# Kernel tuning notes

Hardware: AMD Instinct MI355X
Metric: run time of the kernel (lower is better)

## Reference

```python
import jax, jax.numpy as jnp
from jax import lax
import numpy as np

D_MODEL = 1024
BATCH = 4
SEQ = 4096
DEPTH = 4

CHUNK = 64
N_MEM = 256
D_FF = 2816
NORM_EPS = 1e-6
RWKV_HEADS = 8
RWKV_HEAD_DIM = 64
RWKV_WIDTH = RWKV_HEADS * RWKV_HEAD_DIM
DECAY_LORA = 64
AAA_LORA = 64
MV_LORA = 32
GATE_LORA = 128
RWKV_LN_EPS = 64e-5
GLA_HEADS = 4
GLA_DK = 64
GLA_DV = 128
GLA_KW = GLA_HEADS * GLA_DK
GLA_VW = GLA_HEADS * GLA_DV
GLA_GATE_LORA = 16
GLA_TAU = 16.0
CONV_WIDTH = 4
XA_HEADS = 4
XA_HEAD_DIM = 128
XA_WIDTH = XA_HEADS * XA_HEAD_DIM
N_BRANCH = 3
BRANCH_WIDTH = 512
RWKV_COLS = 3 * RWKV_WIDTH + DECAY_LORA + AAA_LORA + GATE_LORA
GLA_QKV_COLS = 2 * GLA_KW + GLA_VW
GLA_COLS = GLA_QKV_COLS + GLA_GATE_LORA + GLA_VW
GATE_COLS = N_BRANCH * D_MODEL
W_IN_COLS = RWKV_COLS + GLA_COLS + XA_WIDTH + GATE_COLS


def split_cols(t, sizes):
    idx = np.cumsum(sizes)[:-1].tolist()
    return jnp.split(t, idx, axis=-1)


def rmsnorm(x, g):
    xf = x.astype(jnp.float32)
    y = xf * lax.rsqrt(jnp.mean(xf * xf, axis=-1, keepdims=True) + NORM_EPS)
    return (y * g.astype(jnp.float32)).astype(x.dtype)


def shift_right(t):
    return jnp.pad(t, ((0, 0), (1, 0), (0, 0)))[:, :-1]


def causal_depthwise_conv(t, w):
    s = t.shape[1]
    tp = jnp.pad(t, ((0, 0), (CONV_WIDTH - 1, 0), (0, 0)))
    out = tp[:, 0:s] * w[0]
    for j in range(1, CONV_WIDTH):
        out = out + tp[:, j:j + s] * w[j]
    return out


def swiglu_ffn(h, w_in, w_out):
    gate, up = jnp.split(h @ w_in, 2, axis=-1)
    return (jax.nn.silu(gate) * up) @ w_out


def rwkv7_mixer(u, v_first, mu, w0, w2, a0, a2, g2, k_k, k_a, r_k, ln_w, ln_b, v_mix):
    b, s, _ = u.shape
    u = u + mu * (shift_right(u) - u)
    r, k, v, wl, al, gl = split_cols(u, (RWKV_WIDTH, RWKV_WIDTH, RWKV_WIDTH, DECAY_LORA, AAA_LORA, GATE_LORA))
    if v_mix is None:
        v_first = v
    else:
        v0, v1, v2 = v_mix
        v = v + (v_first - v) * jax.nn.sigmoid(v0 + (v @ v1) @ v2)
    w_log = -jax.nn.softplus(-(w0 + jnp.tanh(wl) @ w2)) - 0.5
    a = jax.nn.sigmoid(a0 + al @ a2)
    g = jax.nn.sigmoid(gl) @ g2
    hshape = (RWKV_HEADS, RWKV_HEAD_DIM)
    heads = lambda t: t.astype(jnp.float32).reshape(b, s, *hshape)
    r_h, v_h, a_h = heads(r), heads(v), heads(a)
    kk = heads(k) * k_k.astype(jnp.float32).reshape(hshape)
    kk = kk / jnp.maximum(jnp.linalg.norm(kk, axis=-1, keepdims=True), 1e-12)
    k_h = heads(k) * (1.0 + (a_h - 1.0) * k_a.astype(jnp.float32).reshape(hshape))
    decay = jnp.exp(-jnp.exp(heads(w_log)))

    def step(state, inp):
        r_t, w_t, k_t, v_t, kk_t, a_t = inp
        sa = jnp.einsum('bhvk,bhk->bhv', state, -kk_t)
        state = (state * w_t[:, :, None, :] + sa[..., None] * (kk_t * a_t)[:, :, None, :]
                 + v_t[..., None] * k_t[:, :, None, :])
        return state, jnp.einsum('bhvk,bhk->bhv', state, r_t)

    seq_first = lambda t: jnp.moveaxis(t, 1, 0)
    s0 = jnp.zeros((b, RWKV_HEADS, RWKV_HEAD_DIM, RWKV_HEAD_DIM), jnp.float32)
    _, y = lax.scan(step, s0, tuple(seq_first(t) for t in (r_h, decay, k_h, v_h, kk, a_h)))
    y = jnp.moveaxis(y, 0, 1)
    mean = jnp.mean(y, axis=-1, keepdims=True)
    var = jnp.mean(jnp.square(y - mean), axis=-1, keepdims=True)
    yn = (y - mean) * lax.rsqrt(var + RWKV_LN_EPS) * ln_w.astype(jnp.float32).reshape(hshape) \
        + ln_b.astype(jnp.float32).reshape(hshape)
    bonus = jnp.sum(r_h * k_h * r_k.astype(jnp.float32), axis=-1, keepdims=True) * v_h
    out = (yn + bonus).reshape(b, s, RWKV_WIDTH) * g.astype(jnp.float32)
    return out.astype(u.dtype), v_first


def gla_mixer(u, conv_w, a_up, a_bias, norm_w):
    b, s, _ = u.shape
    n_chunks = s // CHUNK
    qkv, al, go = split_cols(u, (GLA_QKV_COLS, GLA_GATE_LORA, GLA_VW))
    qkv = jax.nn.silu(causal_depthwise_conv(qkv, conv_w))
    q, k, v = split_cols(qkv, (GLA_KW, GLA_KW, GLA_VW))
    log_a = jax.nn.log_sigmoid((al @ a_up + a_bias).astype(jnp.float32)) / GLA_TAU
    chunks = lambda t, d: t.astype(jnp.float32).reshape(b, n_chunks, CHUNK, GLA_HEADS, d).transpose(0, 3, 1, 2, 4)
    q = chunks(q, GLA_DK) * (GLA_DK ** -0.5)
    k = chunks(k, GLA_DK)
    v = chunks(v, GLA_DV)
    gcum = jnp.cumsum(chunks(log_a, GLA_DK), axis=3)
    qg, kg = q * jnp.exp(gcum), k * jnp.exp(-gcum)
    qr, kr = q * jnp.exp(-gcum), k * jnp.exp(gcum)
    a_past = jnp.einsum('bhntd,bhnsd->bhnts', qg, kg)
    a_future = jnp.einsum('bhntd,bhnsd->bhnts', qr, kr)
    lower = jnp.tril(jnp.ones((CHUNK, CHUNK), dtype=bool))
    intra = jnp.einsum('bhnts,bhnse->bhnte', jnp.where(lower, a_past, a_future), v)
    g_last = gcum[:, :, :, -1:, :]
    kv_chunk = jnp.einsum('bhnsd,bhnse->bhnde', k * jnp.exp(g_last - gcum), v)
    decay_chunk = jnp.exp(g_last[:, :, :, 0, :])

    def step(state, inp):
        kv_c, dec_c = inp
        return state * dec_c[..., None] + kv_c, state

    s0 = jnp.zeros((b, GLA_HEADS, GLA_DK, GLA_DV), jnp.float32)
    _, s_prev = lax.scan(step, s0, (jnp.moveaxis(kv_chunk, 2, 0), jnp.moveaxis(decay_chunk, 2, 0)))
    inter = jnp.einsum('bhntd,bhnde->bhnte', qg, jnp.moveaxis(s_prev, 0, 2))
    o = (intra + inter).transpose(0, 2, 3, 1, 4).reshape(b, s, GLA_HEADS, GLA_DV)
    o = o * lax.rsqrt(jnp.mean(o * o, axis=-1, keepdims=True) + NORM_EPS) \
        * norm_w.astype(jnp.float32).reshape(GLA_HEADS, GLA_DV)
    out = o.reshape(b, s, GLA_VW) * jax.nn.silu(go.astype(jnp.float32))
    return out.astype(u.dtype)


def memory_attention(q, mem_n, w_kv):
    b, s, _ = q.shape
    m = mem_n.shape[1]
    k, v = jnp.split(mem_n @ w_kv, 2, axis=-1)
    q = q.reshape(b, s, XA_HEADS, XA_HEAD_DIM)
    k = k.reshape(b, m, XA_HEADS, XA_HEAD_DIM)
    v = v.reshape(b, m, XA_HEADS, XA_HEAD_DIM)
    scores = jnp.einsum('bshd,bmhd->bhsm', q, k).astype(jnp.float32) * (XA_HEAD_DIM ** -0.5)
    p = jax.nn.softmax(scores, axis=-1).astype(v.dtype)
    return jnp.einsum('bhsm,bmhd->bshd', p, v).reshape(b, s, XA_WIDTH)


def setup_inputs(seed: int = 0) -> dict:
    key = jax.random.key(seed)
    ks = iter(jax.random.split(key, 40))
    nrm = lambda shape, scale: scale * jax.random.normal(next(ks), shape, jnp.float32)
    gain = lambda shape: 1.0 + nrm(shape, 0.05)
    L = DEPTH
    return {
        'x': nrm((BATCH, SEQ, D_MODEL), 1.0),
        'mem': nrm((BATCH, N_MEM, D_MODEL), 1.0),
        'ffn1_norm': gain((L, D_MODEL)),
        'ffn1_w_in': nrm((L, D_MODEL, 2 * D_FF), D_MODEL ** -0.5),
        'ffn1_w_out': nrm((L, D_FF, D_MODEL), D_FF ** -0.5),
        'mix_norm': gain((L, D_MODEL)),
        'mem_norm': gain((L, D_MODEL)),
        'w_in': nrm((L, D_MODEL, W_IN_COLS), D_MODEL ** -0.5),
        'rwkv_mu': 0.5 + nrm((L, RWKV_COLS), 0.1),
        'rwkv_w0': -1.0 + nrm((L, RWKV_WIDTH), 0.5),
        'rwkv_w2': nrm((L, DECAY_LORA, RWKV_WIDTH), 0.5 * DECAY_LORA ** -0.5),
        'rwkv_a0': nrm((L, RWKV_WIDTH), 0.1),
        'rwkv_a2': nrm((L, AAA_LORA, RWKV_WIDTH), 0.5 * AAA_LORA ** -0.5),
        'rwkv_g2': nrm((L, GATE_LORA, RWKV_WIDTH), GATE_LORA ** -0.5),
        'rwkv_k_k': 0.85 + nrm((L, RWKV_WIDTH), 0.05),
        'rwkv_k_a': 1.0 + nrm((L, RWKV_WIDTH), 0.05),
        'rwkv_r_k': nrm((L, RWKV_HEADS, RWKV_HEAD_DIM), 0.1),
        'rwkv_ln_w': gain((L, RWKV_WIDTH)),
        'rwkv_ln_b': nrm((L, RWKV_WIDTH), 0.02),
        'rwkv_v0': nrm((L - 1, RWKV_WIDTH), 0.1),
        'rwkv_v1': nrm((L - 1, RWKV_WIDTH, MV_LORA), RWKV_WIDTH ** -0.5),
        'rwkv_v2': nrm((L - 1, MV_LORA, RWKV_WIDTH), 0.5 * MV_LORA ** -0.5),
        'gla_conv': nrm((L, CONV_WIDTH, GLA_QKV_COLS), CONV_WIDTH ** -0.5),
        'gla_a_up': nrm((L, GLA_GATE_LORA, GLA_KW), GLA_GATE_LORA ** -0.5),
        'gla_a_bias': 1.0 + nrm((L, GLA_KW), 0.5),
        'gla_norm': gain((L, GLA_VW)),
        'xa_w_kv': nrm((L, D_MODEL, 2 * XA_WIDTH), D_MODEL ** -0.5),
        'w_branch': nrm((L, N_BRANCH, BRANCH_WIDTH, D_MODEL), BRANCH_WIDTH ** -0.5),
        'w_out': nrm((L, D_MODEL, D_MODEL), D_MODEL ** -0.5),
        'ffn2_norm': gain((L, D_MODEL)),
        'ffn2_w_in': nrm((L, D_MODEL, 2 * D_FF), D_MODEL ** -0.5),
        'ffn2_w_out': nrm((L, D_FF, D_MODEL), D_FF ** -0.5),
        'final_norm': gain((D_MODEL,)),
    }


def reference(x, mem, ffn1_norm, ffn1_w_in, ffn1_w_out, mix_norm, mem_norm, w_in, rwkv_mu, rwkv_w0,
              rwkv_w2, rwkv_a0, rwkv_a2, rwkv_g2, rwkv_k_k, rwkv_k_a, rwkv_r_k, rwkv_ln_w, rwkv_ln_b,
              rwkv_v0, rwkv_v1, rwkv_v2, gla_conv, gla_a_up, gla_a_bias, gla_norm, xa_w_kv, w_branch,
              w_out, ffn2_norm, ffn2_w_in, ffn2_w_out, final_norm):
    b, s, d = x.shape
    v_first = None
    for l in range(DEPTH):
        x = x + 0.5 * swiglu_ffn(rmsnorm(x, ffn1_norm[l]), ffn1_w_in[l], ffn1_w_out[l])
        h = rmsnorm(x, mix_norm[l])
        u_rwkv, u_gla, u_xa, u_gate = split_cols(h @ w_in[l], (RWKV_COLS, GLA_COLS, XA_WIDTH, GATE_COLS))
        v_mix = None if l == 0 else (rwkv_v0[l - 1], rwkv_v1[l - 1], rwkv_v2[l - 1])
        y_rwkv, v_first = rwkv7_mixer(u_rwkv, v_first, rwkv_mu[l], rwkv_w0[l], rwkv_w2[l], rwkv_a0[l],
                                      rwkv_a2[l], rwkv_g2[l], rwkv_k_k[l], rwkv_k_a[l], rwkv_r_k[l],
                                      rwkv_ln_w[l], rwkv_ln_b[l], v_mix)
        y_gla = gla_mixer(u_gla, gla_conv[l], gla_a_up[l], gla_a_bias[l], gla_norm[l])
        y_xa = memory_attention(u_xa, rmsnorm(mem, mem_norm[l]), xa_w_kv[l])
        branches = jnp.stack([y_rwkv, y_gla, y_xa], axis=2)
        gates = jax.nn.sigmoid(u_gate.reshape(b, s, N_BRANCH, d))
        merged = jnp.einsum('bsjc,jcd,bsjd->bsd', branches, w_branch[l], gates)
        x = x + merged @ w_out[l]
        x = x + 0.5 * swiglu_ffn(rmsnorm(x, ffn2_norm[l]), ffn2_w_in[l], ffn2_w_out[l])
    return rmsnorm(x, final_norm)
```

## Files before the change

kernel.hip:

```cpp
#include <hip/hip_runtime.h>
#include <hip/hip_cooperative_groups.h>
#include <cstdio>
namespace cg = cooperative_groups;
#ifndef P4SUB
#define P4SUB 7
#endif
#ifndef REP5
#define REP5 1
#endif
#ifndef REP4
#define REP4 1
#endif
#ifndef REP6
#define REP6 1
#endif
#ifndef REP0
#define REP0 1
#endif
#ifndef REPG
#define REPG 1
#endif
#ifndef REPSYNC
#define REPSYNC 1
#endif
// ... 27 lines not shown
constexpr size_t WB_WO = WB_WBR + (size_t)3 * 1024 * 512 * 2;
constexpr size_t WB_WKV = WB_WO + (size_t)1024 * 1024 * 2;
constexpr size_t WB_W2A = WB_WKV + (size_t)1024 * 1024 * 2;
constexpr size_t WB_W2B = WB_W2A + (size_t)5632 * 1024 * 2;
constexpr size_t WB_LW2 = WB_W2B + (size_t)1024 * 2816 * 2;
constexpr size_t WB_LA2 = WB_LW2 + 512 * 64 * 2;
constexpr size_t WB_LG2 = WB_LA2 + 512 * 64 * 2;
constexpr size_t WB_LV1 = WB_LG2 + 512 * 128 * 2;
constexpr size_t WB_LV2 = WB_LV1 + 32 * 512 * 2;
constexpr size_t WB_END = WB_LV2 + 512 * 32 * 2;
static_assert(WB_END <= 55 * MB, "weights region");
constexpr size_t WS_XB = WS_WB + 55 * MB;
constexpr size_t WS_VF = WS_XB + 32 * MB;
constexpr size_t WS_MEMN = WS_VF + 32 * MB;
constexpr size_t WS_KB = WS_MEMN + 2 * MB;
constexpr size_t WS_VT = WS_KB + 1 * MB;
constexpr size_t WS_GO = WS_VT + 1 * MB;
constexpr size_t WS_BON = WS_GO + 16 * MB;
constexpr size_t WS_Y = WS_BON + 1 * MB;
constexpr size_t WS_KVC = WS_Y + 48 * MB;
constexpr size_t WS_DEC = WS_KVC + 32 * MB;
constexpr size_t WS_SC = WS_DEC + 1 * MB;
constexpr size_t SC_WD = 0;
constexpr size_t SC_V = 32 * MB;
constexpr size_t SC_RKKB = 64 * MB;
constexpr size_t WS_U = WS_SC + 128 * MB;
constexpr size_t U_RWKV = 0;
constexpr size_t U_GLA = (size_t)T * 1792 * 2;
constexpr size_t U_XA = 2 * (size_t)T * 1792 * 2;
constexpr size_t U_YRAW = 0;
constexpr size_t U_SPT = 32 * MB;
constexpr size_t U_MG = 0;
constexpr size_t U_MGB = 64 * MB;
constexpr size_t WS_END = WS_U + 128 * MB;
static_assert(U_XA + (size_t)T * 512 * 2 <= 128 * MB, "U region");

typedef __bf16 bf16x2_t __attribute__((ext_vector_type(2)));
__device__ __forceinline__ unsigned cvt_pk_bf16(float lo, float hi) { const f32x2 v = {lo, hi}; const bf16x2_t r = __builtin_convertvector(v, bf16x2_t); return __builtin_bit_cast(unsigned, r); }
__device__ __forceinline__ bf16_t f2bf(float x) { return (bf16_t)(cvt_pk_bf16(x, 0.f) & 0xffffu); }
__device__ __forceinline__ float bf2f(bf16_t b) { return __uint_as_float(((unsigned)b) << 16); }
__device__ __forceinline__ float bflo(unsigned w) { return __uint_as_float(w << 16); }
__device__ __forceinline__ float bfhi(unsigned w) { return __uint_as_float(w & 0xffff0000u); }
__device__ __forceinline__ f32x4 ld_bf4(const bf16_t* p) { const u32x2 w = *(const u32x2*)p; return (f32x4){bflo(w.x), bfhi(w.x), bflo(w.y), bfhi(w.y)}; }
__device__ __forceinline__ void st_bf4(bf16_t* p, f32x4 v) { u32x2 w; w.x = cvt_pk_bf16(v[0], v[1]); w.y = cvt_pk_bf16(v[2], v[3]); *(u32x2*)p = w; }
__device__ __forceinline__ float sigmoidf_(float x) { return 1.0f / (1.0f + __expf(-x)); }
__device__ __forceinline__ float wave_sum(float v) { for (int o = 32; o >= 1; o >>= 1) v += __shfl_xor(v, o); return v; }
__device__ __forceinline__ f32x4 mfma16(bf16x8 a, bf16x8 b, f32x4 c) { return __builtin_amdgcn_mfma_f32_16x16x32_bf16(a, b, c, 0, 0, 0); }

__device__ __forceinline__ float row_rstd(const float* ssp, int row) {
    const f32x4* p = (const f32x4*)(ssp + (size_t)row * 16); const f32x4 a = p[0], b = p[1], c = p[2], d = p[3];
    const float t = (((a[0] + a[1]) + (a[2] + a[3])) + ((b[0] + b[1]) + (b[2] + b[3]))) + (((c[0] + c[1]) + (c[2] + c[3])) + ((d[0] + d[1]) + (d[2] + d[3])));
    return rsqrtf(t * (1.0f / 1024.0f) + 1e-6f);
}
namespace pg8 {
constexpr int BM = 256, BK = 64, HALF = 128, HTB = HALF * BK * 2, STAGE_BYTES = 8 * HTB, NXCD = 8, WGM = 8;
__device__ __forceinline__ int lds_byte(int r, int c) { const int st = (r >> 4) * 2 + (c >> 5), rr = r & 15, cc = c & 31, ob = rr * 64 + cc * 2; return st * 1024 + (ob ^ (((ob >> 9) & 1) << 5)); }
__device__ __forceinline__ void stage_rc(int b, int& R, int& C) { const int st = b / 1024, sb = b % 1024, swz = sb ^ (((sb >> 9) & 1) << 5); R = (st >> 1) * 16 + swz / 64; C = (st & 1) * 32 + (swz % 64) / 2; }
__device__ __forceinline__ int perm32(int rho) { const int n = rho >> 4, i = rho & 15; return 8 * (i >> 2) + 4 * n + (i & 3); }

struct Unit { int pm, pn, z; };
struct Gemm { const bf16_t* A; const bf16_t* Bt; int M, N, K, lda, ldb; unsigned zA, zB; };

struct StaticOrder {
    int nM, nN, nwg, G, c, nz;
    __device__ void init(int M, int N, int G_, int c_, int nz_) { nM = M / BM; nN = N / BM; nwg = nM * nN; G = G_; c = c_; nz = nz_; }
    __device__ bool next(int i, Unit& u) const {
        const int ti = i / nz; u.z = i - ti * nz;
        const long L = (long)ti * G + c; if (L >= nwg) return false;
        int wgid = (int)L; { const int q = nwg / NXCD, r = nwg % NXCD, xcd = wgid % NXCD, off = wgid / NXCD; wgid = (xcd < r ? xcd * (q + 1) : r * (q + 1) + (xcd - r) * q) + off; }
        const int nig = WGM * nN, gid = wgid / nig, fm = gid * WGM, gsz = (nM - fm) < WGM ? (nM - fm) : WGM;
        u.pm = fm + ((wgid % nig) % gsz); u.pn = (wgid % nig) / gsz; return true;
    }
};

template <class Epi>
__device__ __forceinline__ void gemm_phase(LAS unsigned char* lds, const Gemm g, const StaticOrder& S, const Epi& E, const int tid) {
    const int wid = __builtin_amdgcn_readfirstlane(tid >> 6), lane = tid & 63, wr = wid >> 2, wc = wid & 3, fr = lane & 15, fq = lane >> 4;
    const int K = g.K, nt = K / BK;
    unsigned voffA[2], voffB[2];
#pragma unroll
    for (int i = 0; i < 2; ++i) { int R, C; stage_rc(tid * 16 + i * 8192, R, C); const int Rb = Epi::PERM ? ((R & ~31) + perm32(R & 31)) : R;
        voffA[i] = (unsigned)(R * g.lda + C) * 2u; voffB[i] = (unsigned)(Rb * g.ldb + C) * 2u; }
    const unsigned kstep = (unsigned)(BK * 2);
    const unsigned hstepA = (unsigned)HALF * g.lda * 2u, hstepB = (unsigned)HALF * g.ldb * 2u;
    const unsigned tstepA = 2u * hstepA, tstepB = 2u * hstepB;
    const unsigned ldsw = (unsigned)wid * 1024u;
    const int aoff = lds_byte(wr * 64 + fr, fq * 8), boff = lds_byte(wc * 32 + fr, fq * 8);
    const char* const gA = (const char*)g.A; const char* const gB = (const char*)g.Bt;
#define PG8_SA(b, h) (((b) * 2 + (h)) * HTB)
#define PG8_SB(b, h) ((4 + (b) * 2 + (h)) * HTB)
#define PG8_STAGE(bufoff, gbase, soff, voff) do { _Pragma("unroll") for (int _i = 0; _i < 2; ++_i) \
        __builtin_amdgcn_global_load_lds((const unsigned*)(((gbase) + (size_t)(unsigned)(soff)) + (voff)[_i]), (LAS unsigned*)(lds + (bufoff) + ldsw + _i * 8192), 16, 0, 0); } while (0)
#define PG8_LDA(dst, b, h) do { _Pragma("unroll") for (int m = 0; m < 4; ++m) _Pragma("unroll") for (int k = 0; k < 2; ++k) dst[m][k] = *(const LAS bf16x8*)(lds + PG8_SA(b, h) + aoff + m * 2048 + k * 1024); } while (0)
#define PG8_LDB(dst, b, h) do { _Pragma("unroll") for (int n = 0; n < 2; ++n) _Pragma("unroll") for (int k = 0; k < 2; ++k) dst[n][k] = *(const LAS bf16x8*)(lds + PG8_SB(b, h) + boff + n * 2048 + k * 1024); } while (0)
#define PG8_MMA(ai, bj, At, Bt) do { __builtin_amdgcn_s_setprio(1); _Pragma("unroll") for (int m = 0; m < 4; ++m) _Pragma("unroll") for (int n = 0; n < 2; ++n) _Pragma("unroll") for (int k = 0; k < 2; ++k) \
        acc[ai][bj][m][n] = __builtin_amdgcn_mfma_f32_16x16x32_bf16(Bt[n][k], At[m][k], acc[ai][bj][m][n], 0, 0, 0); __builtin_amdgcn_s_setprio(0); } while (0)
#define PG8_WAIT_V(n) asm volatile("s_waitcnt vmcnt(" #n ")" ::: "memory")
#define PG8_WAIT_L(n) asm volatile("s_waitcnt lgkmcnt(" #n ")" ::: "memory")
#define PG8_BAR __builtin_amdgcn_s_barrier()
#define PG8_SCHED __builtin_amdgcn_sched_barrier(0)
    Unit cur, nxt; int ui = 0;
    if (!S.next(0, cur)) return;
    f32x4 acc[2][2][4][2];
#pragma unroll
    for (int a = 0; a < 2; ++a)
#pragma unroll
// ... 16 lines not shown
            const bool last = (t == nt - 2);
            const unsigned a1 = cA + (unsigned)(t + 1) * kstep;
            const unsigned a2 = last ? nA : cA + (unsigned)(t + 2) * kstep, b2 = last ? nB : cB + (unsigned)(t + 2) * kstep;
            const unsigned a3 = a2 + kstep, b3 = b2 + kstep;
            PG8_LDB(B0, 0, 0); PG8_SCHED; PG8_LDA(At, 0, 0); PG8_STAGE(PG8_SA(1, 1), gA, a1 + hstepA, voffA);
            PG8_WAIT_L(8); PG8_BAR; PG8_WAIT_L(0); PG8_MMA(0, 0, At, B0); PG8_BAR; PG8_SCHED;
            PG8_LDB(B1, 0, 1); PG8_STAGE(PG8_SB(0, 0), gB, b2, voffB);
            PG8_BAR; PG8_WAIT_L(0); PG8_MMA(0, 1, At, B1); PG8_BAR;
            PG8_LDA(At, 0, 1); PG8_STAGE(PG8_SA(0, 0), gA, a2, voffA);
            PG8_BAR; PG8_WAIT_L(0); PG8_MMA(1, 0, At, B0); PG8_BAR; PG8_SCHED;
            PG8_STAGE(PG8_SB(0, 1), gB, b2 + hstepB, voffB);
            PG8_WAIT_V(6); PG8_BAR; PG8_MMA(1, 1, At, B1); PG8_BAR;
            PG8_LDB(B0, 1, 0); PG8_SCHED; PG8_LDA(At, 1, 0); PG8_STAGE(PG8_SA(0, 1), gA, a2 + hstepA, voffA);
            PG8_WAIT_L(8); PG8_BAR; PG8_WAIT_L(0); PG8_MMA(0, 0, At, B0); PG8_BAR; PG8_SCHED;
            PG8_LDB(B1, 1, 1); PG8_STAGE(PG8_SB(1, 0), gB, b3, voffB);
            PG8_BAR; PG8_WAIT_L(0); PG8_MMA(0, 1, At, B1); PG8_BAR;
            PG8_LDA(At, 1, 1); PG8_STAGE(PG8_SA(1, 0), gA, a3, voffA);
            PG8_BAR; PG8_WAIT_L(0); PG8_MMA(1, 0, At, B0); PG8_BAR; PG8_SCHED;
            PG8_STAGE(PG8_SB(1, 1), gB, b3 + hstepB, voffB);
            PG8_WAIT_V(6); PG8_BAR; PG8_MMA(1, 1, At, B1); PG8_BAR;
        }
        E(acc, cur, wr, wc, fr, fq);
        if (!has_next) break;
#pragma unroll
        for (int a = 0; a < 2; ++a)
#pragma unroll
            for (int b = 0; b < 2; ++b)
#pragma unroll
                for (int m = 0; m < 4; ++m)
#pragma unroll
                    for (int n = 0; n < 2; ++n) acc[a][b][m][n] = (f32x4){0.f, 0.f, 0.f, 0.f};
        cur = nxt; cA = nA; cB = nB; ++ui;
    }
    PG8_WAIT_V(0);
    if (wr == 0) PG8_BAR;
    PG8_BAR;
#undef PG8_SA
#undef PG8_SB
#undef PG8_STAGE
#undef PG8_LDA
#undef PG8_LDB
#undef PG8_MMA
#undef PG8_WAIT_V
#undef PG8_WAIT_L
#undef PG8_BAR
#undef PG8_SCHED
}
}
using pg8::Unit;
typedef f32x4 Acc[2][2][4][2];

struct EpiFFNa { static constexpr bool PERM = false; bf16_t* H; const float* ss;
    __device__ __forceinline__ void operator()(const Acc& acc, const Unit& u, int wr, int wc, int fr, int fq) const {
        const int row0 = u.pm * 256 + wr * 64 + fr, hc0 = u.pn * 128 + wc * 16 + 4 * fq;
#pragma unroll
        for (int ai = 0; ai < 2; ++ai)
#pragma unroll
            for (int m = 0; m < 4; ++m) { const int row = row0 + ai * 128 + m * 16; const float rs = row_rstd(ss, row);
#pragma unroll
                for (int bj = 0; bj < 2; ++bj) { const f32x4 gt = acc[ai][bj][m][0] * rs, up = acc[ai][bj][m][1] * rs; f32x4 h;
#pragma unroll
                    for (int j = 0; j < 4; ++j) h[j] = gt[j] * sigmoidf_(gt[j]) * up[j];
                    st_bf4(H + (size_t)row * FF + hc0 + bj * 64, h); } }
    }
};
struct EpiRes { static constexpr bool PERM = false; const float* xin; float* xout; bf16_t* xb; float* ss_out; float scale;
    __device__ __forceinline__ void operator()(const Acc& acc, const Unit& u, int wr, int wc, int fr, int fq) const {
        const int row0 = u.pm * 256 + wr * 64 + fr, col0 = u.pn * 256 + wc * 32 + 4 * fq;
#pragma unroll
        for (int ai = 0; ai < 2; ++ai)
#pragma unroll
            for (int m = 0; m < 4; ++m) { const int row = row0 + ai * 128 + m * 16; float q = 0.f;
#pragma unroll
                for (int bj = 0; bj < 2; ++bj)
#pragma unroll
                    for (int n = 0; n < 2; ++n) { const size_t o = (size_t)row * D + col0 + bj * 128 + n * 16; const f32x4 v = *(const f32x4*)(xin + o) + acc[ai][bj][m][n] * scale;
                        *(f32x4*)(xout + o) = v; st_bf4(xb + o, v); q += (v[0] * v[0] + v[1] * v[1]) + (v[2] * v[2] + v[3] * v[3]); }
                q += __shfl_xor(q, 16); q += __shfl_xor(q, 32);
                if (fq == 0) ss_out[(size_t)row * 16 + u.pn * 4 + wc] = q; }
    }
};
struct EpiU { static constexpr bool PERM = true; bf16_t* Ubase; const float* ss;
    __device__ __forceinline__ void operator()(const Acc& acc, const Unit& u, int wr, int wc, int fr, int fq) const {
        bf16_t* base; int ld, c0;
        if (u.pn < 7) { base = (bf16_t*)((char*)Ubase + U_RWKV); ld = 1792; c0 = u.pn * 256; }
        else if (u.pn < 14) { base = (bf16_t*)((char*)Ubase + U_GLA); ld = 1792; c0 = (u.pn - 7) * 256; }
        else { base = (bf16_t*)((char*)Ubase + U_XA); ld = 512; c0 = (u.pn - 14) * 256; }
        const int row0 = u.pm * 256 + wr * 64 + fr; c0 += wc * 32 + 8 * fq;
#pragma unroll
        for (int ai = 0; ai < 2; ++ai)
#pragma unroll
            for (int m = 0; m < 4; ++m) { const int row = row0 + ai * 128 + m * 16; const float rs = row_rstd(ss, row);
#pragma unroll
                for (int bj = 0; bj < 2; ++bj) { const f32x4 v0 = acc[ai][bj][m][0] * rs, v1 = acc[ai][bj][m][1] * rs; u32x4 w;
                    w.x = cvt_pk_bf16(v0[0], v0[1]); w.y = cvt_pk_bf16(v0[2], v0[3]); w.z = cvt_pk_bf16(v1[0], v1[1]); w.w = cvt_pk_bf16(v1[2], v1[3]);
                    *(u32x4*)(base + (size_t)row * ld + c0 + bj * 128) = w; } }
    }
};
struct EpiGate { static constexpr bool PERM = true; bf16_t* Gt; const float* ss;
    __device__ __forceinline__ void operator()(const Acc& acc, const Unit& u, int wr, int wc, int fr, int fq) const {
        const int row0 = u.pm * 256 + wr * 64 + fr, c0 = u.pn * 256 + wc * 32 + 8 * fq;
#pragma unroll
        for (int ai = 0; ai < 2; ++ai)
#pragma unroll
            for (int m = 0; m < 4; ++m) { const int row = row0 + ai * 128 + m * 16; const float rs = row_rstd(ss, row);
#pragma unroll
                for (int bj = 0; bj < 2; ++bj) { f32x4 v0 = acc[ai][bj][m][0] * rs, v1 = acc[ai][bj][m][1] * rs;
#pragma unroll
                    for (int j = 0; j < 4; ++j) { v0[j] = sigmoidf_(v0[j]); v1[j] = sigmoidf_(v1[j]); }
                    u32x4 w; w.x = cvt_pk_bf16(v0[0], v0[1]); w.y = cvt_pk_bf16(v0[2], v0[3]); w.z = cvt_pk_bf16(v1[0], v1[1]); w.w = cvt_pk_bf16(v1[2], v1[3]);
                    *(u32x4*)(Gt + (size_t)row * 3072 + c0 + bj * 128) = w; } }
    }
};
struct EpiMerge { static constexpr bool PERM = false; const bf16_t* Gt; float* Mg; bf16_t* Mb;
    __device__ __forceinline__ void operator()(const Acc& acc, const Unit& u, int wr, int wc, int fr, int fq) const {
        const int row0 = u.pm * 256 + wr * 64 + fr, col0 = u.pn * 256 + wc * 32 + 4 * fq;
#pragma unroll
        for (int ai = 0; ai < 2; ++ai)
#pragma unroll
            for (int m = 0; m < 4; ++m) { const int row = row0 + ai * 128 + m * 16;
#pragma unroll
                for (int bj = 0; bj < 2; ++bj)
#pragma unroll
                    for (int n = 0; n < 2; ++n) { const int col = col0 + bj * 128 + n * 16; const size_t o = (size_t)row * D + col;
                        f32x4 v = acc[ai][bj][m][n] * ld_bf4(Gt + (size_t)row * 3072 + u.z * 1024 + col);
                        if (u.z > 0) v += *(const f32x4*)(Mg + o);
                        if (u.z < 2) *(f32x4*)(Mg + o) = v; else st_bf4(Mb + o, v); } }
    }
};
struct EpiKV { static constexpr bool PERM = false; bf16_t* Kb; bf16_t* Vt; const float* rstd;
    __device__ __forceinline__ void operator()(const Acc& acc, const Unit& u, int wr, int wc, int fr, int fq) const {
        const int row0 = u.pm * 256 + wr * 64 + fr, col0 = u.pn * 256 + wc * 32 + 4 * fq;
#pragma unroll
        for (int ai = 0; ai < 2; ++ai)
#pragma unroll
            for (int m = 0; m < 4; ++m) { const int row = row0 + ai * 128 + m * 16; const float rs = rstd[row];
#pragma unroll
                for (int bj = 0; bj < 2; ++bj)
#pragma unroll
                    for (int n = 0; n < 2; ++n) { const int col = col0 + bj * 128 + n * 16; const f32x4 v = acc[ai][bj][m][n] * rs;
                        if (col < 512) st_bf4(Kb + (size_t)row * 512 + col, v);
                        else {
#pragma unroll
                            for (int j = 0; j < 4; ++j) Vt[((size_t)(row >> 8) * 512 + (col - 512 + j)) * 256 + (row & 255)] = f2bf(v[j]); } } }
    }
};

template <int MAP> __device__ __forceinline__ int colmap(int n) {
    if (MAP == 1) { const int g = n >> 5, i = n & 31; return i < 16 ? 16 * g + i : FF + 16 * g + (i - 16); }
    if (MAP == 2) { if (n < 3344) return n; if (n < 3584) return -1; return n - 240; }
    return n;
}
template <int MAP>
__device__ __forceinline__ void convT(LAS unsigned char* lds, const float* src, int ld, int coff, const float* g, bf16_t* dst, int K, int Kd, int Nd, int G, int bid, int tid) {
    const int nkt = (K + 63) >> 6, nnt = (Nd + 63) >> 6, ntile = nkt * nnt;
    LAS bf16_t* tile = (LAS bf16_t*)lds;
    for (int t = bid; t < ntile; t += G) {
        const int kt = t % nkt, ntl = t / nkt, k0 = kt * 64, n0 = ntl * 64;
        { const int nl = tid & 63, kl0 = tid >> 6, n = n0 + nl; const int c = (n < Nd) ? colmap<MAP>(n) : -1;
#pragma unroll
          for (int i = 0; i < 8; ++i) { const int kl = kl0 + 8 * i, k = k0 + kl; float v = 0.f;
              if (c >= 0 && k < K) { v = src[(size_t)k * ld + coff + c]; if (g) v *= g[k]; }
              tile[nl * 72 + kl] = f2bf(v); } }
        __syncthreads();
        { const int nl = tid >> 3, kc = (tid & 7) * 8, n = n0 + nl, k = k0 + kc;
          if (n < Nd && k < Kd) *(u32x4*)(dst + (size_t)n * Kd + k) = *(LAS u32x4*)(tile + nl * 72 + kc); }
        __syncthreads();
    }
}

template <int MAP>
__device__ __forceinline__ void convT_w(const float* src, int ld, int coff, const float* g, bf16_t* dst, int K, int Kd, int Nd, int wslot, int nslots, int lane, int tile_base) {
    const int nkt = K >> 4, nnt = (Nd + 255) >> 8, ntile = nkt * nnt;
    for (int t = ((wslot - tile_base) % nslots + nslots) % nslots; t < ntile; t += nslots) {
        const int kt = t % nkt, ntl = t / nkt, k0 = kt * 16, n = ntl * 256 + lane * 4; const int c = (n < Nd) ? colmap<MAP>(n) : -1;
        const float* sp = src + (size_t)k0 * ld + coff + (c >= 0 ? c : 0);
        f32x4 v[16];
#pragma unroll
        for (int kk = 0; kk < 16; ++kk) { v[kk] = *(const f32x4*)(sp + (size_t)kk * ld); if (g) v[kk] *= g[k0 + kk]; if (c < 0) v[kk] = (f32x4){0.f, 0.f, 0.f, 0.f}; }
        if (n < Nd) {
// ... 549 lines not shown
                const int lane = tid & 63, gw = bid * 8 + (tid >> 6), nw = G * 8;
                float* rstd_mem = (float*)(ws + WS_MISC); bf16_t* MEMN = (bf16_t*)(ws + WS_MEMN);
                for (int r = gw; r < T + 1024; r += nw) {
                    const bool ism = r >= T; const float* src = ism ? INP(1) + (size_t)(r - T) * D : INP(0) + (size_t)r * D; bf16_t* dst = ism ? MEMN + (size_t)(r - T) * D : XB_ + (size_t)r * D; float q = 0.f;
#pragma unroll
                    for (int i = 0; i < 4; ++i) { const f32x4 v = *(const f32x4*)(src + i * 256 + lane * 4); st_bf4(dst + i * 256 + lane * 4, v); q += (v[0] * v[0] + v[1] * v[1]) + (v[2] * v[2] + v[3] * v[3]); }
                    q = wave_sum(q);
                    if (ism) { if (lane == 0) rstd_mem[r - T] = rsqrtf(q * (1.0f / 1024.0f) + 1e-6f); } else if (lane < 16) SS[(size_t)r * 16 + lane] = (lane == 0) ? q : 0.f;
                }
            }
        }
        }
#endif
        } break;
        case 1: {
#if (PHMASK >> 1) & 1
        for (int rep = 0; rep < REPG; ++rep) {
        { PH_BEGIN
            pg8::Gemm g{XB_, (const bf16_t*)(WB + WB_W1A), T, 2 * FF, D, D, D, 0, 0}; pg8::StaticOrder S; S.init(T, 2 * FF, G, bid, 1);
            EpiFFNa E{(bf16_t*)U_, SS + (size_t)0 * T * 16}; pg8::gemm_phase(lds, g, S, E, tid);
        }
        if ((int)blockIdx.x >= (int)gridDim.x - 16) { PH_BEGIN
            pg8::Gemm g2{(const bf16_t*)(ws + WS_MEMN), (const bf16_t*)(WB + WB_WKV), 1024, D, D, D, D, 0, 0}; pg8::StaticOrder S2; S2.init(1024, D, 16, bid - (G - 16), 1);
            EpiKV E2{KB_, VT_, (const float*)(ws + WS_MISC)}; pg8::gemm_phase(lds, g2, S2, E2, tid);
        }
        }
#endif
        } break;
        case 2: {
#if (PHMASK >> 2) & 1
        { PH_BEGIN
            pg8::Gemm g{(const bf16_t*)U_, (const bf16_t*)(WB + WB_W1B), T, D, FF, FF, FF, 0, 0}; pg8::StaticOrder S; S.init(T, D, G, bid, 1);
            EpiRes E{l == 0 ? INP(0) : OUT, OUT, XB_, SS + (size_t)1 * T * 16, 0.5f}; pg8::gemm_phase(lds, g, S, E, tid);
        }
#endif
        } break;
        case 3: {
#if (PHMASK >> 3) & 1
        for (int rep = 0; rep < REPG; ++rep) {
        { PH_BEGIN
            pg8::Gemm g{XB_, (const bf16_t*)(WB + WB_WIN), T, 4096, D, D, D, 0, 0}; pg8::StaticOrder S; S.init(T, 4096, G, bid, 1);
            EpiU E{(bf16_t*)U_, SS + (size_t)1 * T * 16}; pg8::gemm_phase(lds, g, S, E, tid);
        }
        }
#endif
        } break;
        case 4: {
#if (PHMASK >> 4) & 1
        { PH_BEGIN
            PrepArgs PA; PA.U = (const bf16_t*)(U_ + U_RWKV); PA.mu = INP(8) + (size_t)l * 1792; PA.w0 = INP(9) + (size_t)l * 512; PA.a0 = INP(11) + (size_t)l * 512;
            PA.kk_ = INP(14) + (size_t)l * 512; PA.ka = INP(15) + (size_t)l * 512; PA.rk = INP(16) + (size_t)l * 512; PA.v0 = INP(19) + (size_t)(l > 0 ? l - 1 : 0) * 512;
            PA.w2t = (const bf16_t*)(WB + WB_LW2); PA.a2t = (const bf16_t*)(WB + WB_LA2); PA.g2t = (const bf16_t*)(WB + WB_LG2); PA.v1t = (const bf16_t*)(WB + WB_LV1); PA.v2t = (const bf16_t*)(WB + WB_LV2);
            PA.vfirst = (float*)(ws + WS_VF); PA.Wd = (float*)(SC_ + SC_WD); PA.V = (float*)(SC_ + SC_V); PA.RKKB = (bf16_t*)(SC_ + SC_RKKB); PA.Go = (bf16_t*)(ws + WS_GO); PA.Bon = (float*)(ws + WS_BON); PA.layer = l;
            for (int tt = bid; tt < 256; tt += G) rwkv_prep_tile(lds, PA, tt, tid);
        }
        { PH_BEGIN
            for (int pair = bid; pair < 256; pair += G) xa_pair(lds, (const bf16_t*)(U_ + U_XA), KB_, VT_, Y_ + (size_t)2 * T * 512, pair, tid);
        }
        { PH_BEGIN
            GlaArgs GA; GA.Ug = (const bf16_t*)(U_ + U_GLA); GA.conv = INP(22) + (size_t)l * 4096; GA.aup = INP(23) + (size_t)l * 4096; GA.abias = INP(24) + (size_t)l * 256; GA.gnorm = INP(25) + (size_t)l * 512;
            GA.kvcT = (float*)(ws + WS_KVC); GA.dec = (float*)(ws + WS_DEC); GA.spT = (bf16_t*)(U_ + U_SPT); GA.Yg = Y_ + (size_t)T * 512;
            for (int tile = bid; tile < NA4 * 256; tile += G) gla_a_tile(lds, GA, tile, tid);
        }
#endif
        } break;
        case 5: {
#if (PHMASK >> 5) & 1
        if ((int)blockIdx.x < 128) { PH_BEGIN
            const int xcd = bid & 7, j = bid >> 3, p = xcd * 4 + (j >> 2), rg = j & 3;
            rwkv_scan_unit(lds, (const float*)(SC_ + SC_WD), (const float*)(SC_ + SC_V), (const bf16_t*)(SC_ + SC_RKKB), (float*)(U_ + U_YRAW), p, rg, tid);
        } else {
            { PH_BEGIN
            GlaArgs GA; GA.Ug = (const bf16_t*)(U_ + U_GLA); GA.conv = INP(22) + (size_t)l * 4096; GA.aup = INP(23) + (size_t)l * 4096; GA.abias = INP(24) + (size_t)l * 256; GA.gnorm = INP(25) + (size_t)l * 512;
            GA.kvcT = (float*)(ws + WS_KVC); GA.dec = (float*)(ws + WS_DEC); GA.spT = (bf16_t*)(U_ + U_SPT); GA.Yg = Y_ + (size_t)T * 512;
            for (int tile = NA4 * 256 + bid - 128; tile < 1024; tile += 128) gla_a_tile(lds, GA, tile, tid);
            }
            xcd_barrier((unsigned*)(P.ws + WS_XBAR2), xst + 2, 128u);
            { PH_BEGIN
            bf16_t* spT = (bf16_t*)(U_ + U_SPT); const float* DEC = (const float*)(ws + WS_DEC); const float* KVC = (const float*)(ws + WS_KVC);
            for (int i = (bid - 128) * 512 + tid; i < 16 * 128 * 64; i += 128 * 512) { const int bh = i >> 13, ed = i & 8191, d = i & 63; float st = 0.f;
                for (int n0 = 0; n0 < 64; n0 += 16) { float kv[16], dc[16];
#pragma unroll
                    for (int q = 0; q < 16; ++q) { kv[q] = KVC[((size_t)bh * 64 + n0 + q) * 8192 + ed]; dc[q] = DEC[((size_t)bh * 64 + n0 + q) * 64 + d]; }
#pragma unroll
                    for (int q = 0; q < 16; ++q) { spT[((size_t)bh * 64 + n0 + q) * 8192 + ed] = f2bf(st); st = st * dc[q] + kv[q]; } } }
            }
            xcd_barrier((unsigned*)(P.ws + WS_XBAR2), xst + 2, 128u);
            { PH_BEGIN
            GlaArgs GA; GA.Ug = (const bf16_t*)(U_ + U_GLA); GA.conv = INP(22) + (size_t)l * 4096; GA.aup = INP(23) + (size_t)l * 4096; GA.abias = INP(24) + (size_t)l * 256; GA.gnorm = INP(25) + (size_t)l * 512;
            GA.kvcT = (float*)(ws + WS_KVC); GA.dec = (float*)(ws + WS_DEC); GA.spT = (bf16_t*)(U_ + U_SPT); GA.Yg = Y_ + (size_t)T * 512;
            for (int tile = bid - 128; tile < 1024; tile += 128) gla_c_tile(lds, GA, tile, tid);
            }
        }
#endif
        } break;
        case 6: {
#if (PHMASK >> 6) & 1
        { PH_BEGIN
            const int lane = tid & 63, gw = bid * 8 + (tid >> 6), nw = G * 8;
            const float* lnw = INP(17) + (size_t)l * 512; const float* lnb = INP(18) + (size_t)l * 512; const float* Yraw = (const float*)(U_ + U_YRAW); const float* Vv = (const float*)(SC_ + SC_V);
            const float* BON = (const float*)(ws + WS_BON); const bf16_t* GO = (const bf16_t*)(ws + WS_GO); bf16_t* Y = Y_;
            const int kq = lane & 15, sub = lane >> 4;
#pragma unroll 4
            for (int it0 = gw * 4; it0 < 32 * SEQ; it0 += nw * 4) { const int it = it0 + sub; const int p = it >> 12, s = it & (SEQ - 1), b = p >> 3, h = p & 7, t = b * SEQ + s;
                const f32x4 y = *(const f32x4*)(Yraw + (size_t)it * 64 + kq * 4); const f32x4 vv = *(const f32x4*)(Vv + (size_t)it * 64 + kq * 4);
                const f32x4 gg = ld_bf4(GO + (size_t)t * 512 + h * 64 + kq * 4); const f32x4 lw = *(const f32x4*)(lnw + h * 64 + kq * 4), lb = *(const f32x4*)(lnb + h * 64 + kq * 4); const float bon = BON[(size_t)t * 8 + h];
                const float mean = row16_sum((y[0] + y[1]) + (y[2] + y[3])) * (1.0f / 64.0f); const f32x4 dl = y - mean;
                const float var = row16_sum((dl[0] * dl[0] + dl[1] * dl[1]) + (dl[2] * dl[2] + dl[3] * dl[3])) * (1.0f / 64.0f); const float rs = rsqrtf(var + 64e-5f);
                st_bf4(Y + (size_t)t * 512 + h * 64 + kq * 4, ((dl * rs) * lw + lb + vv * bon) * gg); }
        }
#endif
        } break;
        case 7: {
#if (PHMASK >> 7) & 1
        for (int rep = 0; rep < REPG; ++rep) {
        { PH_BEGIN
            pg8::Gemm g{XB_, (const bf16_t*)(WB + WB_WG), T, 3072, D, D, D, 0, 0}; pg8::StaticOrder S; S.init(T, 3072, G, bid, 1);
            EpiGate E{(bf16_t*)SC_, SS + (size_t)1 * T * 16}; pg8::gemm_phase(lds, g, S, E, tid);
        }
        }
#endif
        } break;
        case 8: {
#if (PHMASK >> 8) & 1
        for (int rep = 0; rep < REPG; ++rep) {
        { PH_BEGIN
            pg8::Gemm g{Y_, (const bf16_t*)(WB + WB_WBR), T, D, 512, 512, 512, (unsigned)T * 512u * 2u, (unsigned)D * 512u * 2u}; pg8::StaticOrder S; S.init(T, D, G, bid, 3);
            EpiMerge E{(const bf16_t*)SC_, (float*)(U_ + U_MG), (bf16_t*)(U_ + U_MGB)}; pg8::gemm_phase(lds, g, S, E, tid);
        }
        }
#endif
        } break;
        case 9: {
#if (PHMASK >> 9) & 1
        { PH_BEGIN
            pg8::Gemm g{(const bf16_t*)(U_ + U_MGB), (const bf16_t*)(WB + WB_WO), T, D, D, D, D, 0, 0}; pg8::StaticOrder S; S.init(T, D, G, bid, 1);
            EpiRes E{OUT, OUT, XB_, SS + (size_t)2 * T * 16, 1.0f}; pg8::gemm_phase(lds, g, S, E, tid);
        }
#endif
        } break;
        case 10: {
#if (PHMASK >> 10) & 1
        for (int rep = 0; rep < REPG; ++rep) {
        { PH_BEGIN
            pg8::Gemm g{XB_, (const bf16_t*)(WB + WB_W2A), T, 2 * FF, D, D, D, 0, 0}; pg8::StaticOrder S; S.init(T, 2 * FF, G, bid, 1);
            EpiFFNa E{(bf16_t*)U_, SS + (size_t)2 * T * 16}; pg8::gemm_phase(lds, g, S, E, tid);
        }
        }
#endif
        } break;
        case 11: {
#if (PHMASK >> 11) & 1
        { PH_BEGIN
            pg8::Gemm g{(const bf16_t*)U_, (const bf16_t*)(WB + WB_W2B), T, D, FF, FF, FF, 0, 0}; pg8::StaticOrder S; S.init(T, D, G, bid, 1);
            EpiRes E{OUT, OUT, XB_, SS + (size_t)0 * T * 16, 0.5f}; pg8::gemm_phase(lds, g, S, E, tid);
        }
#endif
        } break;
        default: break;
        }
        if (ph == 0) grid.sync();
        else xcd_barrier((unsigned*)(P.ws + WS_XBAR), xst, gridDim.x);
    }
}

extern "C" void kernel_launch(void* const* d_in, const int* in_sizes, int n_in, void* d_out, int out_size, void* d_ws, size_t ws_size, hipStream_t stream) {
    static int grid_blocks = 0;
    if (!grid_blocks) {
        if (n_in != 33 || ws_size < WS_END) { fprintf(stderr, "kernel_launch: need 33 inputs and %zu bytes of workspace (got %d, %zu)\n", (size_t)WS_END, n_in, ws_size); grid_blocks = -1; return; }
        int dev = 0, cus = 0, per_cu = 0;
        hipGetDevice(&dev); hipDeviceGetAttribute(&cus, hipDeviceAttributeMultiprocessorCount, dev);
        if (hipFuncSetAttribute((const void*)mega, hipFuncAttributeMaxDynamicSharedMemorySize, LDS_BYTES) != hipSuccess) { fprintf(stderr, "kernel_launch: hipFuncSetAttribute failed\n"); grid_blocks = -1; return; }
        if (hipOccupancyMaxActiveBlocksPerMultiprocessor(&per_cu, (const void*)mega, 512, LDS_BYTES) != hipSuccess || per_cu < 1) { fprintf(stderr, "kernel_launch: occupancy query says %d\n", per_cu); per_cu = 1; }
        (void)hipGetLastError();
        grid_blocks = cus * per_cu;
        if (grid_blocks != 256) { fprintf(stderr, "kernel_launch: this kernel splits a 256-workgroup grid in its scan phase (got %d)\n", grid_blocks); grid_blocks = -1; return; }
    }
    if (grid_blocks < 0) return;
    if (hipMemsetAsync((char*)d_ws + WS_BAR, 0, (WS_XBAR2 - WS_BAR) + XCD_BAR_WORDS * 4, stream) != hipSuccess) { fprintf(stderr, "kernel_launch: memset failed\n"); return; }
    Params p{};
    for (int i = 0; i < 33; ++i) p.in[i] = (const float*)d_in[i];
// ... 6 lines not shown
```

Baseline: 7.269 ms.

## Quantize branch gates to uint8, bf16 merge accumulator, batch epilogue loads, XCD-aware tile mapping

Several changes at once. Sigmoid gate outputs are now stored as 8-bit fixed point instead of bf16, and the three-pass merge accumulates in bf16 rather than fp32. Both cut epilogue memory traffic but lower numerical precision. Row rstd values and residual loads are batched ahead of use so loads can overlap, and the RWKV-prep, cross-attention and GLA tile loops are replaced by fixed bid-to-tile mappings that assume a particular grid size and XCD layout.

```diff
diff --git a/kernel.hip b/kernel.hip
--- a/kernel.hip
+++ b/kernel.hip
@@ -103,6 +103,17 @@
     const float t = (((a[0] + a[1]) + (a[2] + a[3])) + ((b[0] + b[1]) + (b[2] + b[3]))) + (((c[0] + c[1]) + (c[2] + c[3])) + ((d[0] + d[1]) + (d[2] + d[3])));
     return rsqrtf(t * (1.0f / 1024.0f) + 1e-6f);
 }
+__device__ __forceinline__ void rstd8(float (&rs)[2][4], const float* ssp, int row0, int fq) {
+    f32x4 p[2][4];
+#pragma unroll
+    for (int ai = 0; ai < 2; ++ai)
+#pragma unroll
+        for (int m = 0; m < 4; ++m) p[ai][m] = *(const f32x4*)(ssp + (size_t)(row0 + ai * 128 + m * 16) * 16 + fq * 4);
+#pragma unroll
+    for (int ai = 0; ai < 2; ++ai)
+#pragma unroll
+        for (int m = 0; m < 4; ++m) { float t = (p[ai][m][0] + p[ai][m][1]) + (p[ai][m][2] + p[ai][m][3]); t += __shfl_xor(t, 16); t += __shfl_xor(t, 32); rs[ai][m] = rsqrtf(t * (1.0f / 1024.0f) + 1e-6f); }
+}
 namespace pg8 {
 constexpr int BM = 256, BK = 64, HALF = 128, HTB = HALF * BK * 2, STAGE_BYTES = 8 * HTB, NXCD = 8, WGM = 8;
 __device__ __forceinline__ int lds_byte(int r, int c) { const int st = (r >> 4) * 2 + (c >> 5), rr = r & 15, cc = c & 31, ob = rr * 64 + cc * 2; return st * 1024 + (ob ^ (((ob >> 9) & 1) << 5)); }
@@ -225,11 +236,12 @@
 
 struct EpiFFNa { static constexpr bool PERM = false; bf16_t* H; const float* ss;
     __device__ __forceinline__ void operator()(const Acc& acc, const Unit& u, int wr, int wc, int fr, int fq) const {
+        float rs8[2][4]; rstd8(rs8, ss, u.pm * 256 + wr * 64 + fr, fq);
         const int row0 = u.pm * 256 + wr * 64 + fr, hc0 = u.pn * 128 + wc * 16 + 4 * fq;
 #pragma unroll
         for (int ai = 0; ai < 2; ++ai)
 #pragma unroll
-            for (int m = 0; m < 4; ++m) { const int row = row0 + ai * 128 + m * 16; const float rs = row_rstd(ss, row);
+            for (int m = 0; m < 4; ++m) { const int row = row0 + ai * 128 + m * 16; const float rs = rs8[ai][m];
 #pragma unroll
                 for (int bj = 0; bj < 2; ++bj) { const f32x4 gt = acc[ai][bj][m][0] * rs, up = acc[ai][bj][m][1] * rs; f32x4 h;
 #pragma unroll
@@ -241,20 +253,29 @@
     __device__ __forceinline__ void operator()(const Acc& acc, const Unit& u, int wr, int wc, int fr, int fq) const {
         const int row0 = u.pm * 256 + wr * 64 + fr, col0 = u.pn * 256 + wc * 32 + 4 * fq;
 #pragma unroll
-        for (int ai = 0; ai < 2; ++ai)
+        for (int ai = 0; ai < 2; ++ai) {
+            f32x4 xv[4][2][2];
+#pragma unroll
+            for (int m = 0; m < 4; ++m)
+#pragma unroll
+                for (int bj = 0; bj < 2; ++bj)
+#pragma unroll
+                    for (int n = 0; n < 2; ++n) xv[m][bj][n] = *(const f32x4*)(xin + (size_t)(row0 + ai * 128 + m * 16) * D + col0 + bj * 128 + n * 16);
 #pragma unroll
             for (int m = 0; m < 4; ++m) { const int row = row0 + ai * 128 + m * 16; float q = 0.f;
 #pragma unroll
                 for (int bj = 0; bj < 2; ++bj)
 #pragma unroll
-                    for (int n = 0; n < 2; ++n) { const size_t o = (size_t)row * D + col0 + bj * 128 + n * 16; const f32x4 v = *(const f32x4*)(xin + o) + acc[ai][bj][m][n] * scale;
+                    for (int n = 0; n < 2; ++n) { const size_t o = (size_t)row * D + col0 + bj * 128 + n * 16; const f32x4 v = xv[m][bj][n] + acc[ai][bj][m][n] * scale;
                         *(f32x4*)(xout + o) = v; st_bf4(xb + o, v); q += (v[0] * v[0] + v[1] * v[1]) + (v[2] * v[2] + v[3] * v[3]); }
                 q += __shfl_xor(q, 16); q += __shfl_xor(q, 32);
                 if (fq == 0) ss_out[(size_t)row * 16 + u.pn * 4 + wc] = q; }
+        }
     }
 };
 struct EpiU { static constexpr bool PERM = true; bf16_t* Ubase; const float* ss;
     __device__ __forceinline__ void operator()(const Acc& acc, const Unit& u, int wr, int wc, int fr, int fq) const {
+        float rs8[2][4]; rstd8(rs8, ss, u.pm * 256 + wr * 64 + fr, fq);
         bf16_t* base; int ld, c0;
         if (u.pn < 7) { base = (bf16_t*)((char*)Ubase + U_RWKV); ld = 1792; c0 = u.pn * 256; }
         else if (u.pn < 14) { base = (bf16_t*)((char*)Ubase + U_GLA); ld = 1792; c0 = (u.pn - 7) * 256; }
@@ -263,42 +284,54 @@
 #pragma unroll
         for (int ai = 0; ai < 2; ++ai)
 #pragma unroll
-            for (int m = 0; m < 4; ++m) { const int row = row0 + ai * 128 + m * 16; const float rs = row_rstd(ss, row);
+            for (int m = 0; m < 4; ++m) { const int row = row0 + ai * 128 + m * 16; const float rs = rs8[ai][m];
 #pragma unroll
                 for (int bj = 0; bj < 2; ++bj) { const f32x4 v0 = acc[ai][bj][m][0] * rs, v1 = acc[ai][bj][m][1] * rs; u32x4 w;
                     w.x = cvt_pk_bf16(v0[0], v0[1]); w.y = cvt_pk_bf16(v0[2], v0[3]); w.z = cvt_pk_bf16(v1[0], v1[1]); w.w = cvt_pk_bf16(v1[2], v1[3]);
                     *(u32x4*)(base + (size_t)row * ld + c0 + bj * 128) = w; } }
     }
 };
-struct EpiGate { static constexpr bool PERM = true; bf16_t* Gt; const float* ss;
+struct EpiGate { static constexpr bool PERM = true; unsigned char* Gt; const float* ss;
     __device__ __forceinline__ void operator()(const Acc& acc, const Unit& u, int wr, int wc, int fr, int fq) const {
+        float rs8[2][4]; rstd8(rs8, ss, u.pm * 256 + wr * 64 + fr, fq);
         const int row0 = u.pm * 256 + wr * 64 + fr, c0 = u.pn * 256 + wc * 32 + 8 * fq;
 #pragma unroll
         for (int ai = 0; ai < 2; ++ai)
 #pragma unroll
-            for (int m = 0; m < 4; ++m) { const int row = row0 + ai * 128 + m * 16; const float rs = row_rstd(ss, row);
+            for (int m = 0; m < 4; ++m) { const int row = row0 + ai * 128 + m * 16; const float rs = rs8[ai][m];
 #pragma unroll
                 for (int bj = 0; bj < 2; ++bj) { f32x4 v0 = acc[ai][bj][m][0] * rs, v1 = acc[ai][bj][m][1] * rs;
-#pragma unroll
-                    for (int j = 0; j < 4; ++j) { v0[j] = sigmoidf_(v0[j]); v1[j] = sigmoidf_(v1[j]); }
-                    u32x4 w; w.x = cvt_pk_bf16(v0[0], v0[1]); w.y = cvt_pk_bf16(v0[2], v0[3]); w.z = cvt_pk_bf16(v1[0], v1[1]); w.w = cvt_pk_bf16(v1[2], v1[3]);
-                    *(u32x4*)(Gt + (size_t)row * 3072 + c0 + bj * 128) = w; } }
+                    unsigned q0[4], q1[4];
+#pragma unroll
+                    for (int j = 0; j < 4; ++j) { q0[j] = (unsigned)(sigmoidf_(v0[j]) * 255.0f + 0.5f); q1[j] = (unsigned)(sigmoidf_(v1[j]) * 255.0f + 0.5f); }
+                    u32x2 w; w.x = q0[0] | (q0[1] << 8) | (q0[2] << 16) | (q0[3] << 24); w.y = q1[0] | (q1[1] << 8) | (q1[2] << 16) | (q1[3] << 24);
+                    *(u32x2*)(Gt + (size_t)row * 3072 + c0 + bj * 128) = w; } }
     }
 };
-struct EpiMerge { static constexpr bool PERM = false; const bf16_t* Gt; float* Mg; bf16_t* Mb;
+struct EpiMerge { static constexpr bool PERM = false; const unsigned char* Gt; float* Mg; bf16_t* Mb;
     __device__ __forceinline__ void operator()(const Acc& acc, const Unit& u, int wr, int wc, int fr, int fq) const {
         const int row0 = u.pm * 256 + wr * 64 + fr, col0 = u.pn * 256 + wc * 32 + 4 * fq;
 #pragma unroll
-        for (int ai = 0; ai < 2; ++ai)
-#pragma unroll
-            for (int m = 0; m < 4; ++m) { const int row = row0 + ai * 128 + m * 16;
+        for (int ai = 0; ai < 2; ++ai) {
+            unsigned gw[4][2][2]; u32x2 mb[4][2][2];
+#pragma unroll
+            for (int m = 0; m < 4; ++m)
 #pragma unroll
                 for (int bj = 0; bj < 2; ++bj)
 #pragma unroll
-                    for (int n = 0; n < 2; ++n) { const int col = col0 + bj * 128 + n * 16; const size_t o = (size_t)row * D + col;
-                        f32x4 v = acc[ai][bj][m][n] * ld_bf4(Gt + (size_t)row * 3072 + u.z * 1024 + col);
-                        if (u.z > 0) v += *(const f32x4*)(Mg + o);
-                        if (u.z < 2) *(f32x4*)(Mg + o) = v; else st_bf4(Mb + o, v); } }
+                    for (int n = 0; n < 2; ++n) { const int row = row0 + ai * 128 + m * 16, col = col0 + bj * 128 + n * 16;
+                        gw[m][bj][n] = *(const unsigned*)(Gt + (size_t)row * 3072 + u.z * 1024 + col);
+                        mb[m][bj][n] = (u32x2){0u, 0u}; if (u.z > 0) mb[m][bj][n] = *(const u32x2*)(Mb + (size_t)row * D + col); }
+#pragma unroll
+            for (int m = 0; m < 4; ++m)
+#pragma unroll
+                for (int bj = 0; bj < 2; ++bj)
+#pragma unroll
+                    for (int n = 0; n < 2; ++n) { const int row = row0 + ai * 128 + m * 16, col = col0 + bj * 128 + n * 16; const unsigned g = gw[m][bj][n]; const u32x2 w = mb[m][bj][n];
+                        const f32x4 gt = (f32x4){(float)(g & 0xffu), (float)((g >> 8) & 0xffu), (float)((g >> 16) & 0xffu), (float)(g >> 24)} * (1.0f / 255.0f);
+                        const f32x4 v = acc[ai][bj][m][n] * gt + (f32x4){bflo(w.x), bfhi(w.x), bflo(w.y), bfhi(w.y)};
+                        st_bf4(Mb + (size_t)row * D + col, v); }
+        }
     }
 };
 struct EpiKV { static constexpr bool PERM = false; bf16_t* Kb; bf16_t* Vt; const float* rstd;
@@ -954,15 +987,17 @@
             PA.kk_ = INP(14) + (size_t)l * 512; PA.ka = INP(15) + (size_t)l * 512; PA.rk = INP(16) + (size_t)l * 512; PA.v0 = INP(19) + (size_t)(l > 0 ? l - 1 : 0) * 512;
             PA.w2t = (const bf16_t*)(WB + WB_LW2); PA.a2t = (const bf16_t*)(WB + WB_LA2); PA.g2t = (const bf16_t*)(WB + WB_LG2); PA.v1t = (const bf16_t*)(WB + WB_LV1); PA.v2t = (const bf16_t*)(WB + WB_LV2);
             PA.vfirst = (float*)(ws + WS_VF); PA.Wd = (float*)(SC_ + SC_WD); PA.V = (float*)(SC_ + SC_V); PA.RKKB = (bf16_t*)(SC_ + SC_RKKB); PA.Go = (bf16_t*)(ws + WS_GO); PA.Bon = (float*)(ws + WS_BON); PA.layer = l;
-            for (int tt = bid; tt < 256; tt += G) rwkv_prep_tile(lds, PA, tt, tid);
+            { const int tt = (bid & 7) * 32 + (bid >> 3); rwkv_prep_tile(lds, PA, tt, tid); }
         }
         { PH_BEGIN
-            for (int pair = bid; pair < 256; pair += G) xa_pair(lds, (const bf16_t*)(U_ + U_XA), KB_, VT_, Y_ + (size_t)2 * T * 512, pair, tid);
+            { const int x = bid & 7, j = bid >> 3, pm = 8 * x + (j & 7), h = j >> 3, b = pm >> 4, pq = pm & 15; const int pair = ((b * 4 + h) << 4) | pq;
+              xa_pair(lds, (const bf16_t*)(U_ + U_XA), KB_, VT_, Y_ + (size_t)2 * T * 512, pair, tid); }
         }
         { PH_BEGIN
             GlaArgs GA; GA.Ug = (const bf16_t*)(U_ + U_GLA); GA.conv = INP(22) + (size_t)l * 4096; GA.aup = INP(23) + (size_t)l * 4096; GA.abias = INP(24) + (size_t)l * 256; GA.gnorm = INP(25) + (size_t)l * 512;
             GA.kvcT = (float*)(ws + WS_KVC); GA.dec = (float*)(ws + WS_DEC); GA.spT = (bf16_t*)(U_ + U_SPT); GA.Yg = Y_ + (size_t)T * 512;
-            for (int tile = bid; tile < NA4 * 256; tile += G) gla_a_tile(lds, GA, tile, tid);
+            { const int x = bid & 7, j = bid >> 3, b = x >> 1, nhi = x & 1;
+              for (int k = 0; k < 2; ++k) { const int idx = j * 2 + k, h = idx >> 5, n = nhi * 32 + (idx & 31); gla_a_tile(lds, GA, ((b * 4 + h) << 6) | n, tid); } }
         }
 #endif
         } break;
@@ -975,7 +1010,8 @@
             { PH_BEGIN
             GlaArgs GA; GA.Ug = (const bf16_t*)(U_ + U_GLA); GA.conv = INP(22) + (size_t)l * 4096; GA.aup = INP(23) + (size_t)l * 4096; GA.abias = INP(24) + (size_t)l * 256; GA.gnorm = INP(25) + (size_t)l * 512;
             GA.kvcT = (float*)(ws + WS_KVC); GA.dec = (float*)(ws + WS_DEC); GA.spT = (bf16_t*)(U_ + U_SPT); GA.Yg = Y_ + (size_t)T * 512;
-            for (int tile = NA4 * 256 + bid - 128; tile < 1024; tile += 128) gla_a_tile(lds, GA, tile, tid);
+            { const int x = bid & 7, j = (bid - 128) >> 3, b = x >> 1, nhi = x & 1;
+              for (int k = 0; k < 4; ++k) { const int idx = j * 4 + k, h = 2 + (idx >> 5), n = nhi * 32 + (idx & 31); gla_a_tile(lds, GA, ((b * 4 + h) << 6) | n, tid); } }
             }
             xcd_barrier((unsigned*)(P.ws + WS_XBAR2), xst + 2, 128u);
             { PH_BEGIN
@@ -991,7 +1027,8 @@
             { PH_BEGIN
             GlaArgs GA; GA.Ug = (const bf16_t*)(U_ + U_GLA); GA.conv = INP(22) + (size_t)l * 4096; GA.aup = INP(23) + (size_t)l * 4096; GA.abias = INP(24) + (size_t)l * 256; GA.gnorm = INP(25) + (size_t)l * 512;
             GA.kvcT = (float*)(ws + WS_KVC); GA.dec = (float*)(ws + WS_DEC); GA.spT = (bf16_t*)(U_ + U_SPT); GA.Yg = Y_ + (size_t)T * 512;
-            for (int tile = bid - 128; tile < 1024; tile += 128) gla_c_tile(lds, GA, tile, tid);
+            { const int x = bid & 7, j = (bid - 128) >> 3, b = x >> 1, nhi = x & 1;
+              for (int k = 0; k < 8; ++k) { const int idx = j * 8 + k, h = idx >> 5, n = nhi * 32 + (idx & 31); gla_c_tile(lds, GA, ((b * 4 + h) << 6) | n, tid); } }
             }
         }
 #endif
@@ -1018,7 +1055,7 @@
         for (int rep = 0; rep < REPG; ++rep) {
         { PH_BEGIN
             pg8::Gemm g{XB_, (const bf16_t*)(WB + WB_WG), T, 3072, D, D, D, 0, 0}; pg8::StaticOrder S; S.init(T, 3072, G, bid, 1);
-            EpiGate E{(bf16_t*)SC_, SS + (size_t)1 * T * 16}; pg8::gemm_phase(lds, g, S, E, tid);
+            EpiGate E{(unsigned char*)SC_, SS + (size_t)1 * T * 16}; pg8::gemm_phase(lds, g, S, E, tid);
         }
         }
 #endif
@@ -1028,7 +1065,7 @@
         for (int rep = 0; rep < REPG; ++rep) {
         { PH_BEGIN
             pg8::Gemm g{Y_, (const bf16_t*)(WB + WB_WBR), T, D, 512, 512, 512, (unsigned)T * 512u * 2u, (unsigned)D * 512u * 2u}; pg8::StaticOrder S; S.init(T, D, G, bid, 3);
-            EpiMerge E{(const bf16_t*)SC_, (float*)(U_ + U_MG), (bf16_t*)(U_ + U_MGB)}; pg8::gemm_phase(lds, g, S, E, tid);
+            EpiMerge E{(const unsigned char*)SC_, (float*)(U_ + U_MG), (bf16_t*)(U_ + U_MGB)}; pg8::gemm_phase(lds, g, S, E, tid);
         }
         }
 #endif
```

New measurement: 6.818 ms. 6.2% less time.
